# Performance work log

Measured on AMD Instinct MI355X. Metric: run time of the kernel, lower is better.

The kernel has to match this reference:

```python
import math
import jax
import jax.numpy as jnp
from jax import lax

D_MODEL = 1024
BATCH = 2
SEQ = 8192
DEPTH = 2

GRID_W = 64
CTX_LEN = 256
Q_BLOCK = 128
WINDOW = 128
BAND = Q_BLOCK + 2 * WINDOW
N_BRANCH = 4
N_MOD = 6
EPS = 1e-6
ROPE_THETA = 10000.0
NEG_INF = -1e30
HEAD_DIM = 64
DIFF_HEADS = 4
DIFF_QK_DIM = 64
DIFF_V_DIM = 2 * DIFF_QK_DIM
MLA_HEADS = 8
MLA_Q_LORA = 256
MLA_KV_LORA = 256
MLA_NOPE_DIM = 64
MLA_ROPE_DIM = 32
MLA_V_DIM = 64
GQA_HEADS = 8
GQA_KV_HEADS = 2
SWA_HEADS = 8
SWA_KV_HEADS = 2
BRANCH_WIDTH = 512
D_FF = 2816
SPLIT_WIDTHS = (
    DIFF_HEADS * 2 * DIFF_QK_DIM,
    DIFF_HEADS * 2 * DIFF_QK_DIM,
    DIFF_HEADS * DIFF_V_DIM,
    MLA_Q_LORA,
    MLA_KV_LORA + MLA_ROPE_DIM,
    GQA_HEADS * HEAD_DIM, GQA_KV_HEADS * HEAD_DIM, GQA_KV_HEADS * HEAD_DIM,
    SWA_HEADS * HEAD_DIM, SWA_KV_HEADS * HEAD_DIM, SWA_KV_HEADS * HEAD_DIM,
    N_BRANCH * D_MODEL,
)
IN_WIDTH = sum(SPLIT_WIDTHS)
f32 = jnp.float32


def rms_norm(x, gain=None):
    xf = x.astype(f32)
    y = xf * lax.rsqrt(jnp.mean(xf * xf, axis=-1, keepdims=True) + EPS)
    if gain is not None:
        y = y * gain.astype(f32)
    return y.astype(x.dtype)


def modulate(x, shift, scale):
    return rms_norm(x) * (1.0 + scale) + shift


def axial_rope_tables(row, col, rot_dim):
    axis_dim = rot_dim // 2
    inv = ROPE_THETA ** (-jnp.arange(0, axis_dim, 2, dtype=f32) / axis_dim)
    ang = jnp.concatenate([row[:, None].astype(f32) * inv, col[:, None].astype(f32) * inv], axis=-1)
    return jnp.cos(ang), jnp.sin(ang)


def rope_2d(x, cos, sin):
    xf = x.astype(f32).reshape(*x.shape[:-1], x.shape[-1] // 2, 2)
    x0, x1 = xf[..., 0], xf[..., 1]
    c, s = cos[:, None, :], sin[:, None, :]
    return jnp.stack([x0 * c - x1 * s, x0 * s + x1 * c], axis=-1).reshape(x.shape).astype(x.dtype)


def split_columns(z):
    out, start = [], 0
    for w in SPLIT_WIDTHS:
        out.append(z[..., start:start + w])
        start += w
    return out


def to_blocks(t):
    B, N = t.shape[:2]
    return jnp.moveaxis(t.reshape(B, N // Q_BLOCK, Q_BLOCK, *t.shape[2:]), 1, 0)


def from_blocks(t):
    nb, B = t.shape[:2]
    return jnp.moveaxis(t, 0, 1).reshape(B, nb * Q_BLOCK, *t.shape[3:])


def sweep_query_blocks(fn, q):
    return from_blocks(lax.map(fn, to_blocks(q)))


def window_band(x):
    B, N = x.shape[:2]
    xp = jnp.pad(x, [(0, 0), (WINDOW, WINDOW)] + [(0, 0)] * (x.ndim - 2))
    xb = xp.reshape(B, N // Q_BLOCK + 2, Q_BLOCK, *x.shape[2:])
    return jnp.concatenate([xb[:, :-2], xb[:, 1:-1], xb[:, 2:]], axis=2)


def gqa_attend(q, k, v, scale):
    s = jnp.einsum('bqhgd,bkhd->bhgqk', q, k).astype(f32) * scale
    p = jax.nn.softmax(s, axis=-1).astype(v.dtype)
    return jnp.einsum('bhgqk,bkhd->bqhgd', p, v)


def softmax_with_sink(s, sink):
    col = jnp.broadcast_to(sink.astype(f32)[None, :, :, None, None], s.shape[:-1] + (1,))
    return jax.nn.softmax(jnp.concatenate([col, s], axis=-1), axis=-1)[..., 1:]


def diff_attend(q, k, v, lam):
    s = jnp.einsum('bqhmd,bkhmd->bhmqk', q, k).astype(f32) * (DIFF_QK_DIM ** -0.5)
    p = jax.nn.softmax(s, axis=-1)
    pd = (p[:, :, 0] - lam * p[:, :, 1]).astype(v.dtype)
    return jnp.einsum('bhqk,bkhd->bqhd', pd, v)


def diff_attention(q, k, v, qc, kc, vc, lam_vec, subln, layer_idx, rope, with_ctx_out):
    H, d, dv = DIFF_HEADS, DIFF_QK_DIM, DIFF_V_DIM
    B, N, _ = q.shape
    L = kc.shape[1]
    lam_init = 0.8 - 0.6 * math.exp(-0.3 * layer_idx)
    lv = lam_vec.astype(f32)
    lam = jnp.exp(jnp.sum(lv[0] * lv[1])) - jnp.exp(jnp.sum(lv[2] * lv[3])) + lam_init
    qh = rope_2d(q.reshape(B, N, 2 * H, d), *rope).reshape(B, N, H, 2, d)
    kh = rope_2d(k.reshape(B, N, 2 * H, d), *rope).reshape(B, N, H, 2, d)
    kch = kc.reshape(B, L, H, 2, d)
    vch = vc.reshape(B, L, H, dv)
    k_all = jnp.concatenate([kch, kh], axis=1)
    v_all = jnp.concatenate([vch, v.reshape(B, N, H, dv)], axis=1)

    def finish(o):
        return (rms_norm(o, subln) * (1.0 - lam_init)).reshape(o.shape[0], o.shape[1], H * dv)

    out = finish(sweep_query_blocks(lambda qi: diff_attend(qi, k_all, v_all, lam), qh))
    out_c = None
    if with_ctx_out:
        out_c = finish(diff_attend(qc.reshape(B, L, H, 2, d), kch, vch, lam))
    return out, out_c


def mla_attention(dq, dkv, dqc, dkvc, q_norm, kv_norm, w_uq, w_ukv, rope, with_ctx_out):
    H, dn, dr, dv = MLA_HEADS, MLA_NOPE_DIM, MLA_ROPE_DIM, MLA_V_DIM
    scale = (dn + dr) ** -0.5

    def queries(t, rope):
        B, T, _ = t.shape
        q = (rms_norm(t, q_norm) @ w_uq).reshape(B, T, H, dn + dr)
        if rope is not None:
            q = jnp.concatenate([q[..., :dn], rope_2d(q[..., dn:], *rope)], axis=-1)
        return q[:, :, :, None, :]

    def keys_values(t, rope):
        B, T, _ = t.shape
        c_kv, k_rot = t[..., :MLA_KV_LORA], t[..., MLA_KV_LORA:]
        kv = (rms_norm(c_kv, kv_norm) @ w_ukv).reshape(B, T, H, dn + dv)
        k_rot = k_rot[:, :, None, :]
        if rope is not None:
            k_rot = rope_2d(k_rot, *rope)
        k = jnp.concatenate([kv[..., :dn], jnp.broadcast_to(k_rot, (B, T, H, dr))], axis=-1)
        return k, kv[..., dn:]

    B, N, _ = dq.shape
    L = dkvc.shape[1]
    k, v = keys_values(dkv, rope)
    kc, vc = keys_values(dkvc, None)
    k_all = jnp.concatenate([kc, k], axis=1)
    v_all = jnp.concatenate([vc, v], axis=1)
    out = sweep_query_blocks(lambda qi: gqa_attend(qi, k_all, v_all, scale), queries(dq, rope)).reshape(B, N, H * dv)
    out_c = None
    if with_ctx_out:
        out_c = gqa_attend(queries(dqc, None), kc, vc, scale).reshape(B, L, H * dv)
    return out, out_c


def grid_attention(q, k, v, qc, kc, vc, q_gain, k_gain, rope, with_ctx_out):
    H, Hkv, d = GQA_HEADS, GQA_KV_HEADS, HEAD_DIM
    G = H // Hkv
    scale = d ** -0.5
    B, N, _ = q.shape
    L = kc.shape[1]
    qh = rope_2d(rms_norm(q.reshape(B, N, H, d), q_gain), *rope).reshape(B, N, Hkv, G, d)
    kh = rope_2d(rms_norm(k.reshape(B, N, Hkv, d), k_gain), *rope)
    kch = rms_norm(kc.reshape(B, L, Hkv, d), k_gain)
    vch = vc.reshape(B, L, Hkv, d)
    k_all = jnp.concatenate([kch, kh], axis=1)
    v_all = jnp.concatenate([vch, v.reshape(B, N, Hkv, d)], axis=1)
    out = sweep_query_blocks(lambda qi: gqa_attend(qi, k_all, v_all, scale), qh).reshape(B, N, H * d)
    out_c = None
    if with_ctx_out:
        qch = rms_norm(qc.reshape(B, L, H, d), q_gain).reshape(B, L, Hkv, G, d)
        out_c = gqa_attend(qch, kch, vch, scale).reshape(B, L, H * d)
    return out, out_c


def window_attention(q, k, v, qc, kc, vc, sink, rope, with_ctx_out):
    H, Hkv, d = SWA_HEADS, SWA_KV_HEADS, HEAD_DIM
    G = H // Hkv
    scale = d ** -0.5
    B, N, _ = q.shape
    L = kc.shape[1]
    sink = sink.reshape(Hkv, G)
    qh = rope_2d(q.reshape(B, N, H, d), *rope).reshape(B, N, Hkv, G, d)
    kh = rope_2d(k.reshape(B, N, Hkv, d), *rope)
    kch = kc.reshape(B, L, Hkv, d)
    vch = vc.reshape(B, L, Hkv, d)
    kb = jnp.moveaxis(window_band(kh), 1, 0)
    vb = jnp.moveaxis(window_band(v.reshape(B, N, Hkv, d)), 1, 0)
    i_idx = jnp.arange(Q_BLOCK)[:, None]
    j_idx = jnp.arange(BAND)[None, :]

    def block(args):
        qi, ki, vi, n = args
        s_ctx = jnp.einsum('bqhgd,bkhd->bhgqk', qi, kch).astype(f32) * scale
        s_band = jnp.einsum('bqhgd,bkhd->bhgqk', qi, ki).astype(f32) * scale
        kpos = n * Q_BLOCK - WINDOW + j_idx
        valid = (jnp.abs(j_idx - WINDOW - i_idx) <= WINDOW) & (kpos >= 0) & (kpos < N)
        s_band = jnp.where(valid, s_band, NEG_INF)
        p = softmax_with_sink(jnp.concatenate([s_ctx, s_band], axis=-1), sink).astype(vi.dtype)
        return (jnp.einsum('bhgqk,bkhd->bqhgd', p[..., :L], vch)
                + jnp.einsum('bhgqk,bkhd->bqhgd', p[..., L:], vi))

    out = from_blocks(lax.map(block, (to_blocks(qh), kb, vb, jnp.arange(N // Q_BLOCK)))).reshape(B, N, H * d)
    out_c = None
    if with_ctx_out:
        s = jnp.einsum('bqhgd,bkhd->bhgqk', qc.reshape(B, L, Hkv, G, d), kch).astype(f32) * scale
        p = softmax_with_sink(s, sink).astype(vch.dtype)
        out_c = jnp.einsum('bhgqk,bkhd->bqhgd', p, vch).reshape(B, L, H * d)
    return out, out_c


def merge_branches(outs, g, w_branch, w_out):
    B, T, _ = g.shape
    y = jnp.einsum('btke,ked->btkd', jnp.stack(outs, axis=2), w_branch)
    gate = jax.nn.sigmoid(g.reshape(B, T, N_BRANCH, D_MODEL))
    return jnp.sum(gate * y, axis=2) @ w_out


def token_mixing(h, hc, lp, layer_idx, rope64, rope32, with_ctx_out):
    aq, ak, av, bq, bkv, cq, ck, cv, dq, dk, dv, g = split_columns(h @ lp['w_in'])
    aqc, akc, avc, bqc, bkvc, cqc, ckc, cvc, dqc, dkc, dvc, gc = split_columns(hc @ lp['w_in'])
    oa, oa_c = diff_attention(aq, ak, av, aqc, akc, avc, lp['diff_lambda'], lp['diff_subln'], layer_idx, rope64, with_ctx_out)
    ob, ob_c = mla_attention(bq, bkv, bqc, bkvc, lp['mla_q_norm'], lp['mla_kv_norm'], lp['mla_w_uq'], lp['mla_w_ukv'], rope32, with_ctx_out)
    oc, oc_c = grid_attention(cq, ck, cv, cqc, ckc, cvc, lp['gqa_q_norm'], lp['gqa_k_norm'], rope64, with_ctx_out)
    od, od_c = window_attention(dq, dk, dv, dqc, dkc, dvc, lp['swa_sink'], rope64, with_ctx_out)
    out = merge_branches([oa, ob, oc, od], g, lp['w_branch'], lp['w_out'])
    out_c = None
    if with_ctx_out:
        out_c = merge_branches([oa_c, ob_c, oc_c, od_c], gc, lp['w_branch'], lp['w_out'])
    return out, out_c


def conv_ffn(h, lp):
    u = h @ lp['ffn_w_up']
    T = u.shape[1]
    w = lp['ffn_conv_w']
    up = jnp.pad(u, ((0, 0), (1, 1), (0, 0)))
    u = up[:, :T] * w[0] + up[:, 1:T + 1] * w[1] + up[:, 2:] * w[2] + lp['ffn_conv_b']
    val, gate = jnp.split(u, 2, axis=-1)
    return (jax.nn.silu(gate) * val) @ lp['ffn_w_down']
# ... rest of the reference not shown
```

## Files before the change

### kernel.hip

```cpp
#include <hip/hip_runtime.h>
#include <hip/hip_cooperative_groups.h>
#include <cstdio>
#include <cstdint>
namespace cg = cooperative_groups;

#ifndef PROBE
#define PROBE 0
#endif
#ifndef MK_COOP
#define MK_COOP 1
#endif

typedef unsigned short bf16_t;
typedef short bf16x8 __attribute__((ext_vector_type(8)));
typedef short s16x4 __attribute__((ext_vector_type(4)));
typedef float f32x16 __attribute__((ext_vector_type(16)));
typedef float f32x4 __attribute__((ext_vector_type(4)));
typedef __bf16 bf16x2_t __attribute__((ext_vector_type(2)));
#define DI __device__ __forceinline__
struct Ctx { int tid, bid; };
#define MFMA(a, b, c) __builtin_amdgcn_mfma_f32_32x32x16_bf16((a), (b), (c), 0, 0, 0)

constexpr int R = 16896, RB = 8448, NMAIN = 8192, NCTX = 256, DM = 1024;
constexpr int LDS_BYTES = 139264;
// ... 117 lines not shown
        b[(s + 1) & 1][0] = *(const bf16x8*)(base + offB + co); b[(s + 1) & 1][1] = *(const bf16x8*)(base + offB + 4096 + co);
      }
#pragma unroll
      for (int fi = 0; fi < MF; ++fi) { acc[fi][0] = MFMA(a[s & 1][fi], b[s & 1][0], acc[fi][0]); acc[fi][1] = MFMA(a[s & 1][fi], b[s & 1][1], acc[fi][1]); }
    }
    __syncthreads();
    buf ^= 1;
  }
#undef GSTAGE
}
template <int MF>
DI void zero_acc(f32x16 (&acc)[MF][2]) {
#pragma unroll
  for (int a = 0; a < MF; ++a)
#pragma unroll
    for (int b = 0; b < 2; ++b)
#pragma unroll
      for (int i = 0; i < 16; ++i) acc[a][b][i] = 0.f;
}

DI int rowmap_win(int n) {
  if (n < 1536) return n;
  if (n < 1792) return 3072 + (n - 1536);
  if (n < 2048) return 3328 + (n - 1792);
  if (n < 2080) return 3584 + (n - 2048);
  if (n < 2592) return 1536 + (n - 2080);
  if (n < 2720) return 2048 + (n - 2592);
  if (n < 2848) return 2176 + (n - 2720);
  if (n < 3360) return 2304 + (n - 2848);
  if (n < 3488) return 2816 + (n - 3360);
  if (n < 3616) return 2944 + (n - 3488);
  return 3840 + (n - 3616);
}
DI int rowmap(int mode, int n) {
  switch (mode) {
    case 1: return rowmap_win(n);
    case 2: { int hd = n / 96, d = n - hd * 96; return d < 64 ? hd * 64 + d : 512 + hd * 32 + (d - 64); }
    case 3: { int hd = n >> 7, d = n & 127; return d < 64 ? hd * 64 + d : 512 + hd * 64 + (d - 64); }
    case 4: { if (n < 2816) return 128 * (n >> 6) + (n & 63); int f = n - 2816; return 128 * (f >> 6) + 64 + (f & 63); }
    default: return n;
  }
}
DI void convert_tile(const Ctx cx, const float* __restrict__ src, int N, bf16_t* __restrict__ dst, int ldd, int mode, const float* __restrict__ kscale, int kt, int nt, char* lds) {
  float* lf = (float*)lds;
  const int tid = cx.tid, k0 = kt * 64, n0 = nt * 64;
#pragma unroll
  for (int i = 0; i < 8; ++i) { int e = tid + 512 * i, kk = e >> 6, nn = e & 63; lf[kk * 65 + nn] = (n0 + nn < N) ? src[(size_t)(k0 + kk) * N + n0 + nn] : 0.f; }
  __syncthreads();
  const int nn = tid >> 3, kc = tid & 7;
  float v[8];
#pragma unroll
  for (int j = 0; j < 8; ++j) { v[j] = lf[(kc * 8 + j) * 65 + nn]; if (kscale) v[j] *= kscale[k0 + kc * 8 + j]; }
  uint4 o; o.x = pack2(v[0], v[1]); o.y = pack2(v[2], v[3]); o.z = pack2(v[4], v[5]); o.w = pack2(v[6], v[7]);
  if (n0 + nn < N) *(uint4*)(dst + (size_t)rowmap(mode, n0 + nn) * ldd + k0 + kc * 8) = o;
  __syncthreads();
}
DI void convert_mix(const Ctx cx, const Params& p, int l, char* lds) {
  const int NI = 1936 + 48 + 64 + 512 + 256 + 224;
  for (int it = cx.bid; it < NI; it += gridDim.x) {
    if (it < 1936) { convert_tile(cx, p.w_in + (size_t)l * 1024 * 7712, 7712, (bf16_t*)(p.ws + OFF_WIN), 1024, 1, nullptr, it / 121, it % 121, lds); continue; }
    int i = it - 1936;
    if (i < 48) { convert_tile(cx, p.mla_w_uq + (size_t)l * 256 * 768, 768, (bf16_t*)(p.ws + OFF_WUQ), 256, 2, p.mla_q_norm + l * 256, i / 12, i % 12, lds); continue; }
    i -= 48;
    if (i < 64) { convert_tile(cx, p.mla_w_ukv + (size_t)l * 256 * 1024, 1024, (bf16_t*)(p.ws + OFF_WUKV), 256, 3, p.mla_kv_norm + l * 256, i / 16, i % 16, lds); continue; }
    i -= 64;
    if (i < 512) { int k = i >> 7, j = i & 127; convert_tile(cx, p.w_branch + ((size_t)l * 4 + k) * 512 * 1024, 1024, (bf16_t*)(p.ws + OFF_WBR) + (size_t)k * 1024 * 512, 512, 0, nullptr, j / 16, j % 16, lds); continue; }
    i -= 512;
    if (i < 256) { convert_tile(cx, p.w_out + (size_t)l * 1024 * 1024, 1024, (bf16_t*)(p.ws + OFF_WOUT), 1024, 0, nullptr, i / 16, i % 16, lds); continue; }
    i -= 256;
    *(unsigned*)((bf16_t*)(p.ws + OFF_WIN) + (size_t)(3616 + i) * 1024 + cx.tid * 2) = 0u;
  }
}
DI void convert_ffn(const Ctx cx, const Params& p, int l, char* lds) {
  const int NI = 1408 + 704;
  for (int it = cx.bid; it < NI; it += gridDim.x) {
    if (it < 1408) { convert_tile(cx, p.ffn_w_up + (size_t)l * 1024 * 5632, 5632, (bf16_t*)(p.ws + OFF_WUP), 1024, 4, nullptr, it / 88, it % 88, lds); continue; }
    int i = it - 1408;
    convert_tile(cx, p.ffn_w_down + (size_t)l * 2816 * 1024, 1024, (bf16_t*)(p.ws + OFF_WDN), 2816, 0, nullptr, i / 16, i % 16, lds);
  }
}

DI void sincos_d(double ang, float& co, float& si) {
  const double TWO_PI = 6.283185307179586476925286766559;
  double k = rint(ang / TWO_PI);
  double r = ang - k * TWO_PI;
  double r2 = r * r, ts = r, tc = 1.0, s = r, c = 1.0;
  for (int i = 1; i <= 16; ++i) {
    tc *= -r2 / (double)((2 * i - 1) * (2 * i));
    ts *= -r2 / (double)((2 * i) * (2 * i + 1));
    c += tc; s += ts;
  }
  co = (float)c; si = (float)s;
}
DI void prep0(const Ctx cx, const Params& p, char* lds) {
  const int tid = cx.tid;
  if (cx.bid == 0 && tid < 64) ((int*)(p.ws + OFF_CTR))[tid] = 0;
  for (int idx = cx.bid * NTH + tid; idx < 128 * 16 + 128 * 8; idx += gridDim.x * NTH) {
    if (idx < 2048) {
      int pos = idx >> 4, i = idx & 15;
      double inv = 1.0; for (int j = 0; j < i; ++j) inv *= 0.5623413251903491;
      float co, si; sincos_d((double)pos * inv, co, si);
      ((float2*)(p.ws + OFF_T64))[idx] = make_float2(co, si);
    } else {
      int e = idx - 2048, pos = e >> 3, i = e & 7;
      double inv = 1.0; for (int j = 0; j < i; ++j) inv *= 0.31622776601683794;
      float co, si; sincos_d((double)pos * inv, co, si);
      ((float2*)(p.ws + OFF_T32))[e] = make_float2(co, si);
    }
  }
  float* sl = (float*)lds;
  for (int it = cx.bid; it < 192; it += gridDim.x) {
    int l = it / 96, r = it % 96, cc = r >> 3, kc = r & 7;
    __syncthreads();
    if (tid < 128) {
      int k = kc * 128 + tid;
      sl[tid] = silu_f(p.c[k]); sl[128 + tid] = silu_f(p.c[1024 + k]); sl[256 + tid] = silu_f(p.c_ctx[k]);
    }
    __syncthreads();
    const int col = cc * NTH + tid;
    const float* w = p.w_mod + ((size_t)l * 1024 + kc * 128) * 6144 + col;
    float a0 = 0.f, a1 = 0.f, a2 = 0.f;
#pragma unroll 8
    for (int k = 0; k < 128; ++k) { float wv = w[(size_t)k * 6144]; a0 += sl[k] * wv; a1 += sl[128 + k] * wv; a2 += sl[256 + k] * wv; }
    float* mp = (float*)(p.ws + OFF_MODP) + (size_t)((l * 8 + kc) * 3) * 6144 + col;
    mp[0] = a0; mp[6144] = a1; mp[2 * 6144] = a2;
  }
  __syncthreads();
  convert_mix(cx, p, 0, lds);
}

DI float mod_from_partials(const Params& p, int l, int v, int idx) {
  const float* mp = (const float*)(p.ws + OFF_MODP) + (size_t)(l * 8 * 3 + v) * 6144 + idx;
  float s = p.b_mod[l * 6144 + idx];
#pragma unroll
  for (int k = 0; k < 8; ++k) s += mp[(size_t)k * 3 * 6144];
  return s;
}
DI void norm_phase(const Ctx cx, const Params& p, int l, int which, bool from_inputs, bool partials, bool skip_ctx, char* lds) {
  const int tid = cx.tid, lane = tid & 63, wave = tid >> 6;
  float* ms = (float*)lds;
  const int sh = which ? 3 : 0;
  for (int e = tid; e < 6144; e += NTH) {
    int v = e >> 11, r = e & 2047, idx = (sh + (r >> 10)) * 1024 + (r & 1023);
    ms[e] = partials ? mod_from_partials(p, l, v, idx) : ((const float*)(p.ws + OFF_MODV))[(size_t)(l * 3 + v) * 6144 + idx];
  }
  if (partials) {
    for (int e = cx.bid * NTH + tid; e < 2 * 3 * 6144; e += gridDim.x * NTH) {
      int ll = e / (3 * 6144), r = e % (3 * 6144), v = r / 6144, idx = r % 6144;
      ((float*)(p.ws + OFF_MODV))[e] = mod_from_partials(p, ll, v, idx);
    }
  }
  __syncthreads();
  bf16_t* H = (bf16_t*)(p.ws + OFF_H);
  const int rstride = (int)gridDim.x * 8;
  for (int r0 = cx.bid * 8 + wave; r0 < R; r0 += 2 * rstride) {
    const int r1 = r0 + rstride;
    const int v0 = variant_of(r0), v1 = r1 < R ? variant_of(r1) : 2;
    const bool on0 = !(skip_ctx && v0 == 2), on1 = (r1 < R) && !(skip_ctx && v1 == 2);
    float4 xa[4], xb[4];
    if (on0) { const float* xr = x_row_src(p, from_inputs, r0);
#pragma unroll
      for (int i = 0; i < 4; ++i) xa[i] = *(const float4*)(xr + i * 256 + lane * 4); }
    if (on1) { const float* xr = x_row_src(p, from_inputs, r1);
#pragma unroll
      for (int i = 0; i < 4; ++i) xb[i] = *(const float4*)(xr + i * 256 + lane * 4); }
#pragma unroll
    for (int rr = 0; rr < 2; ++rr) {
      if (!(rr == 0 ? on0 : on1)) continue;
      const int r = rr == 0 ? r0 : r1, v = rr == 0 ? v0 : v1;
      float4 xv[4]; float ss = 0.f;
#pragma unroll
      for (int i = 0; i < 4; ++i) { xv[i] = rr == 0 ? xa[i] : xb[i]; ss += xv[i].x * xv[i].x + xv[i].y * xv[i].y + xv[i].z * xv[i].z + xv[i].w * xv[i].w; }
      ss = wave_sum(ss);
      const float rstd = rsqrtf(ss * (1.f / 1024.f) + EPS);
      const float* shp = ms + v * 2048; const float* scp = shp + 1024;
#pragma unroll
      for (int i = 0; i < 4; ++i) {
        int c = i * 256 + lane * 4;
        float y0 = xv[i].x * rstd * (1.f + scp[c]) + shp[c], y1 = xv[i].y * rstd * (1.f + scp[c + 1]) + shp[c + 1];
        float y2 = xv[i].z * rstd * (1.f + scp[c + 2]) + shp[c + 2], y3 = xv[i].w * rstd * (1.f + scp[c + 3]) + shp[c + 3];
        uint2 o; o.x = pack2(y0, y1); o.y = pack2(y2, y3);
        *(uint2*)(H + (size_t)r * 1024 + c) = o;
      }
    }
  }
  __syncthreads();
}

struct TokInfo { int r, b, pp, trow, tcol; bool is_main; };
DI TokInfo tok_info(int r) { TokInfo t; t.r = r; t.b = r >= RB ? 1 : 0; t.pp = r - t.b * RB; t.is_main = t.pp >= NCTX; int n = t.pp - NCTX; t.trow = (n >> 6) & 127; t.tcol = n & 63; return t; }

DI void epi_qk64(const f32x16& a0, const f32x16& a1, const TokInfo& t, int h, const float* __restrict__ gain, bool rope, float scale,
                 bf16_t* __restrict__ dst, int ld, int col, const float2* __restrict__ T64) {
  float v[2][16];
#pragma unroll
  for (int i = 0; i < 16; ++i) { v[0][i] = a0[i]; v[1][i] = a1[i]; }
  if (gain) {
    float ss = 0.f;
#pragma unroll
    for (int i = 0; i < 16; ++i) ss += v[0][i] * v[0][i] + v[1][i] * v[1][i];
    ss = swap_sum(ss);
    const float rstd = rsqrtf(ss * (1.f / 64.f) + EPS);
#pragma unroll
    for (int fi = 0; fi < 2; ++fi)
#pragma unroll
      for (int i = 0; i < 16; ++i) v[fi][i] *= rstd * gain[fi * 32 + 8 * (i >> 2) + 4 * h + (i & 3)];
  }
  if (rope && t.is_main) {
#pragma unroll
    for (int fi = 0; fi < 2; ++fi) {
      const float2* tb = T64 + (fi == 0 ? t.trow : t.tcol) * 16;
#pragma unroll
      for (int g = 0; g < 4; ++g)
#pragma unroll
        for (int jj = 0; jj < 2; ++jj) {
          float2 cs = tb[4 * g + 2 * h + jj];
          float x0 = v[fi][4 * g + 2 * jj], x1 = v[fi][4 * g + 2 * jj + 1];
          v[fi][4 * g + 2 * jj] = x0 * cs.x - x1 * cs.y;
          v[fi][4 * g + 2 * jj + 1] = x0 * cs.y + x1 * cs.x;
        }
    }
  }
  bf16_t* d = dst + (size_t)t.r * ld + col + 4 * h;
#pragma unroll
  for (int fi = 0; fi < 2; ++fi)
#pragma unroll
    for (int g = 0; g < 4; ++g) {
      uint2 o; o.x = pack2(v[fi][4 * g] * scale, v[fi][4 * g + 1] * scale); o.y = pack2(v[fi][4 * g + 2] * scale, v[fi][4 * g + 3] * scale);
      *(uint2*)(d + fi * 32 + 8 * g) = o;
    }
}
DI void epi_vt(const f32x16& a0, const f32x16& a1, const TokInfo& t, int h, bf16_t* __restrict__ VT, int nh, int head, int dv, int d0, float scale) {
  bf16_t* d = VT + ((size_t)(t.b * nh + head) * dv + d0 + 4 * h) * RB + t.pp;
#pragma unroll
  for (int i = 0; i < 16; ++i) {
    int f = 8 * (i >> 2) + (i & 3);
    d[(size_t)f * RB] = (bf16_t)(pack2(a0[i] * scale, 0.f) & 0xffff);
    d[(size_t)(32 + f) * RB] = (bf16_t)(pack2(a1[i] * scale, 0.f) & 0xffff);
  }
}
DI void epi_plain(const f32x16& a0, const f32x16& a1, const TokInfo& t, int h, bf16_t* __restrict__ dst, int ld, int col, float scale) {
  bf16_t* d = dst + (size_t)t.r * ld + col + 4 * h;
#pragma unroll
  for (int g = 0; g < 4; ++g) {
    uint2 o; o.x = pack2(a0[4 * g] * scale, a0[4 * g + 1] * scale); o.y = pack2(a0[4 * g + 2] * scale, a0[4 * g + 3] * scale);
    *(uint2*)(d + 8 * g) = o;
    uint2 q; q.x = pack2(a1[4 * g] * scale, a1[4 * g + 1] * scale); q.y = pack2(a1[4 * g + 2] * scale, a1[4 * g + 3] * scale);
    *(uint2*)(d + 32 + 8 * g) = q;
  }
}

DI void gemm_in_phase(const Ctx cx, const Params& p, int l, char* lds, int skip_epi = 0) {
  const int tid = cx.tid, lane = tid & 63, wave = tid >> 6, wm = wave >> 2, wn = wave & 3, l31 = lane & 31, h = lane >> 5;
  const bf16_t* W = (const bf16_t*)(p.ws + OFF_WIN);
  const bf16_t* H = (const bf16_t*)(p.ws + OFF_H);
  const float2* T64 = (const float2*)(p.ws + OFF_T64);
  const float2* T32 = (const float2*)(p.ws + OFF_T32);
  const float qs64 = 0.125f * LOG2E;
  XCD_ITEMS_BEGIN(66, 15)
    const int tt = tti;
    f32x16 acc[4][2]; zero_acc<4>(acc);
    gemm_core<4>(cx, W + (size_t)ft * 256 * 1024, 1024, H, 1024, tt * 256, 0, R - 1, 1024, acc, lds);
    if (skip_epi) { if (acc[0][0][0] == 12345.678f && acc[1][1][3] == 1.f && acc[2][0][5] == 2.f && acc[3][1][7] == 3.f) ((float*)(p.ws + OFF_CTR))[40] = 1.f; continue; }
#pragma unroll
    for (int gi = 0; gi < 2; ++gi) {
    const int fb = ft * 256 + wm * 128 + gi * 64;
#pragma unroll
    for (int ti = 0; ti < 2; ++ti) {
      const TokInfo t = tok_info(tt * 256 + wn * 64 + ti * 32 + l31);
      const f32x16& a0 = acc[2 * gi][ti]; const f32x16& a1 = acc[2 * gi + 1][ti];
      if (fb < 512) epi_qk64(a0, a1, t, h, nullptr, true, qs64, (bf16_t*)(p.ws + OFF_QA), 512, fb, T64);
      else if (fb < 1024) epi_qk64(a0, a1, t, h, nullptr, true, 1.f, (bf16_t*)(p.ws + OFF_KA), 512, fb - 512, T64);
      else if (fb < 1536) epi_vt(a0, a1, t, h, (bf16_t*)(p.ws + OFF_VA), 4, (fb - 1024) >> 7, 128, (fb - 1024) & 127, 1.f);
      else if (fb < 2048) epi_qk64(a0, a1, t, h, p.gqa_q_norm + l * 64, true, qs64, (bf16_t*)(p.ws + OFF_QC), 512, fb - 1536, T64);
      else if (fb < 2176) epi_qk64(a0, a1, t, h, p.gqa_k_norm + l * 64, true, 1.f, (bf16_t*)(p.ws + OFF_KC), 128, fb - 2048, T64);
      else if (fb < 2304) epi_vt(a0, a1, t, h, (bf16_t*)(p.ws + OFF_VC), 2, (fb - 2176) >> 6, 64, 0, 1.f);
      else if (fb < 2816) epi_qk64(a0, a1, t, h, nullptr, true, qs64, (bf16_t*)(p.ws + OFF_QD), 512, fb - 2304, T64);
      else if (fb < 2944) epi_qk64(a0, a1, t, h, nullptr, true, 1.f, (bf16_t*)(p.ws + OFF_KD), 128, fb - 2816, T64);
      else if (fb < 3072) epi_vt(a0, a1, t, h, (bf16_t*)(p.ws + OFF_VD), 2, (fb - 2944) >> 6, 64, 0, 1.f);
      else if (fb < 3328) epi_plain(a0, a1, t, h, (bf16_t*)(p.ws + OFF_OB), 256, fb - 3072, 1.f);
      else if (fb < 3584) epi_plain(a0, a1, t, h, (bf16_t*)(p.ws + OFF_OB) + (size_t)R * 256, 256, fb - 3328, 1.f);
      else if (fb < 3648) {
        float v[16];
#pragma unroll
        for (int i = 0; i < 16; ++i) v[i] = a0[i];
        if (t.is_main) {
#pragma unroll
          for (int g = 0; g < 4; ++g)
#pragma unroll
            for (int jj = 0; jj < 2; ++jj) {
              float2 cs = g < 2 ? T32[t.trow * 8 + 4 * g + 2 * h + jj] : T32[t.tcol * 8 + 4 * (g - 2) + 2 * h + jj];
              float x0 = v[4 * g + 2 * jj], x1 = v[4 * g + 2 * jj + 1];
              v[4 * g + 2 * jj] = x0 * cs.x - x1 * cs.y; v[4 * g + 2 * jj + 1] = x0 * cs.y + x1 * cs.x;
            }
        }
        bf16_t* d = (bf16_t*)(p.ws + OFF_KB) + (size_t)t.r * 768 + 64 + 4 * h;
#pragma unroll
        for (int g = 0; g < 4; ++g) {
          uint2 o; o.x = pack2(v[4 * g], v[4 * g + 1]); o.y = pack2(v[4 * g + 2], v[4 * g + 3]);
#pragma unroll
          for (int hd = 0; hd < 8; ++hd) *(uint2*)(d + hd * 96 + 8 * g) = o;
        }
      }
    }
    }
  XCD_ITEMS_END
}

DI void gemm_mla_phase(const Ctx cx, const Params& p, char* lds) {
  const int tid = cx.tid, lane = tid & 63, wave = tid >> 6, wm = wave >> 2, wn = wave & 3, l31 = lane & 31, h = lane >> 5;
  const float2* T32 = (const float2*)(p.ws + OFF_T32);
  float* rs = (float*)(lds + LDS_MISC);
  const float qs96 = 0.10206207261596577f * LOG2E;
  XCD_ITEMS_BEGIN(66, 7)
    const int tt = tti, fti = ft;
    const bool isq = fti < 3;
    const int ft2 = isq ? fti : fti - 3;
    const bf16_t* X = (const bf16_t*)(p.ws + OFF_OB) + (isq ? 0 : (size_t)R * 256);
    const bf16_t* W = (const bf16_t*)(p.ws + (isq ? OFF_WUQ : OFF_WUKV)) + (size_t)ft2 * 256 * 256;
    {
      const int row = tid >> 1, half = tid & 1;
      const bf16_t* xr = X + (size_t)(tt * 256 + row) * 256 + half * 128;
      float ss = 0.f;
#pragma unroll
      for (int i = 0; i < 16; ++i) {
        uint4 u = *(const uint4*)(xr + i * 8);
        unsigned w4[4] = {u.x, u.y, u.z, u.w};
#pragma unroll
        for (int j = 0; j < 4; ++j) { float a = __uint_as_float(w4[j] << 16), b = __uint_as_float(w4[j] & 0xffff0000u); ss += a * a + b * b; }
      }
      ss += __shfl_xor(ss, 1);
      if (half == 0) rs[row] = rsqrtf(ss * (1.f / 256.f) + EPS);
    }
    f32x16 acc[4][2]; zero_acc<4>(acc);
    gemm_core<4>(cx, W, 256, X, 256, tt * 256, 0, R - 1, 256, acc, lds);
#pragma unroll
// ... 248 lines not shown
        for (int i = 0; i < 16; ++i) O[o][i] = 0.f;
      float m = -100.f, ls = 0.f;
      bf16x8 qf[6]; load_q<6>(qf, (const bf16_t*)(p.ws + OFF_QB) + (size_t)rq * 768 + head * 96, h);
      attn_core<96, 64, false>(cx, qf,
                               (const bf16_t*)(p.ws + OFF_KB) + (size_t)b * RB * 768 + head * 96, 768,
                               (const bf16_t*)(p.ws + OFF_VB) + (size_t)(b * 8 + head) * 64 * RB, nka, 0, 0, 0, m, ls, O, lds);
      const float inv = 1.f / ls;
#pragma unroll
      for (int o = 0; o < 2; ++o)
#pragma unroll
        for (int i = 0; i < 16; ++i) O[o][i] *= inv;
      store_o<2>(O, (bf16_t*)(p.ws + OFF_OB) + (size_t)rq * 512 + head * 64, h);
    } else if (br == 2) {
      f32x16 O[2];
#pragma unroll
      for (int o = 0; o < 2; ++o)
#pragma unroll
        for (int i = 0; i < 16; ++i) O[o][i] = 0.f;
      float m = -100.f, ls = 0.f;
      const int kvh = head >> 2;
      bf16x8 qf[4]; load_q<4>(qf, (const bf16_t*)(p.ws + OFF_QC) + (size_t)rq * 512 + head * 64, h);
      attn_core<64, 64, false>(cx, qf,
                               (const bf16_t*)(p.ws + OFF_KC) + (size_t)b * RB * 128 + kvh * 64, 128,
                               (const bf16_t*)(p.ws + OFF_VC) + (size_t)(b * 2 + kvh) * 64 * RB, nka, 0, 0, 0, m, ls, O, lds);
      const float inv = 1.f / ls;
#pragma unroll
      for (int o = 0; o < 2; ++o)
#pragma unroll
        for (int i = 0; i < 16; ++i) O[o][i] *= inv;
      store_o<2>(O, (bf16_t*)(p.ws + OFF_QC) + (size_t)rq * 512 + head * 64, h);
    } else {
      f32x16 O[2];
#pragma unroll
      for (int o = 0; o < 2; ++o)
#pragma unroll
        for (int i = 0; i < 16; ++i) O[o][i] = 0.f;
      float m = p.swa_sink[l * 8 + head] * LOG2E, ls = 1.f;
      const int kvh = head >> 2;
      int tb0 = 0, nb = 0;
      if (!isctx) {
        int lo = max(2 * qt - 1, 0) * 128, hi = min(2 * qt + 3, 64) * 128;
        tb0 = 4 + (lo >> 6); nb = (hi - lo) >> 6;
      }
      bf16x8 qf[4]; load_q<4>(qf, (const bf16_t*)(p.ws + OFF_QD) + (size_t)rq * 512 + head * 64, h);
      attn_core<64, 64, true>(cx, qf,
                              (const bf16_t*)(p.ws + OFF_KD) + (size_t)b * RB * 128 + kvh * 64, 128,
                              (const bf16_t*)(p.ws + OFF_VD) + (size_t)(b * 2 + kvh) * 64 * RB, 4, tb0, nb, qt * 256 + wave * 32 + l31, m, ls, O, lds);
      const float inv = 1.f / ls;
#pragma unroll
      for (int o = 0; o < 2; ++o)
#pragma unroll
        for (int i = 0; i < 16; ++i) O[o][i] *= inv;
      store_o<2>(O, (bf16_t*)(p.ws + OFF_QD) + (size_t)rq * 512 + head * 64, h);
    }
  }
}

template <int MF>
DI void stage_tile(const Ctx cx, const f32x16 (&acc)[MF][2], float* U, int fbase_sub) {
  const int tid = cx.tid, lane = tid & 63, wave = tid >> 6, wn = wave & 3, l31 = lane & 31, h = lane >> 5;
#pragma unroll
  for (int ti = 0; ti < 2; ++ti)
#pragma unroll
    for (int fi = 0; fi < MF; ++fi)
#pragma unroll
      for (int g = 0; g < 4; ++g) {
        const int tokl = wn * 64 + ti * 32 + l31, fl = fbase_sub + fi * 32 + 8 * g + 4 * h;
        *(float4*)(U + tokl * 132 + fl) = make_float4(acc[fi][ti][4 * g], acc[fi][ti][4 * g + 1], acc[fi][ti][4 * g + 2], acc[fi][ti][4 * g + 3]);
      }
}
DI void merge_phase(const Ctx cx, const Params& p, int l, char* lds) {
  const int tid = cx.tid, wave = tid >> 6, wm = wave >> 2;
  const int fc = tid & 31, tr = tid >> 5;
  const bf16_t* H = (const bf16_t*)(p.ws + OFF_H);
  float* U = (float*)lds;
  const int ntt = l == 0 ? 66 : 64;
  XCD_ITEMS_BEGIN(ntt, 8)
    const int tt = tt_of(l, tti);
    float4 tot[16];
#pragma unroll
    for (int i = 0; i < 16; ++i) tot[i] = make_float4(0.f, 0.f, 0.f, 0.f);
#pragma unroll 1
    for (int k = 0; k < 4; ++k) {
      bf16_t* Mrow = (bf16_t*)(p.ws + OFF_M) + (size_t)(tt * 256 + tr) * 1024 + ft * 128 + 4 * fc;
      {
        f32x16 acc[2][2]; zero_acc<2>(acc);
        gemm_core<2>(cx, (const bf16_t*)(p.ws + OFF_WIN) + (size_t)(3840 + k * 1024 + ft * 128) * 1024, 1024, H, 1024, tt * 256, 0, R - 1, 1024, acc, lds);
        stage_tile<2>(cx, acc, U, wm * 64);
      }
      __syncthreads();
#pragma unroll
      for (int i = 0; i < 16; ++i) {
        const float4 u = *(const float4*)(U + (i * 16 + tr) * 132 + 4 * fc);
        uint2 g; g.x = pack2(sigmoid_f(u.x), sigmoid_f(u.y)); g.y = pack2(sigmoid_f(u.z), sigmoid_f(u.w));
        *(uint2*)(Mrow + (size_t)i * 16 * 1024) = g;
      }
      __syncthreads();
      {
        f32x16 acc[2][2]; zero_acc<2>(acc);
        const size_t xo = k == 0 ? OFF_QA : (k == 1 ? OFF_OB : (k == 2 ? OFF_QC : OFF_QD));
        gemm_core<2>(cx, (const bf16_t*)(p.ws + OFF_WBR) + (size_t)(k * 1024 + ft * 128) * 512, 512, (const bf16_t*)(p.ws + xo), 512, tt * 256, 0, R - 1, 512, acc, lds);
        stage_tile<2>(cx, acc, U, wm * 64);
      }
      __syncthreads();
#pragma unroll
      for (int i = 0; i < 16; ++i) {
        const float4 u = *(const float4*)(U + (i * 16 + tr) * 132 + 4 * fc);
        const uint2 g = *(const uint2*)(Mrow + (size_t)i * 16 * 1024);
        tot[i].x += __uint_as_float(g.x << 16) * u.x; tot[i].y += __uint_as_float(g.x & 0xffff0000u) * u.y;
        tot[i].z += __uint_as_float(g.y << 16) * u.z; tot[i].w += __uint_as_float(g.y & 0xffff0000u) * u.w;
      }
      __syncthreads();
    }
    bf16_t* M = (bf16_t*)(p.ws + OFF_M);
#pragma unroll
    for (int i = 0; i < 16; ++i) {
      uint2 o; o.x = pack2(tot[i].x, tot[i].y); o.y = pack2(tot[i].z, tot[i].w);
      *(uint2*)(M + (size_t)(tt * 256 + i * 16 + tr) * 1024 + ft * 128 + 4 * fc) = o;
    }
  XCD_ITEMS_END
}

template <int MF>
DI void resid_item(const Ctx cx, const Params& p, const float* modv, const bf16_t* W, int K, const bf16_t* X, bool from_inputs, int tt, int fbase, char* lds, int skip_epi) {
  constexpr int FH = MF == 4 ? 2 : 1, FW = MF == 4 ? 128 : 64 * MF;
  constexpr int LPR = FW / 4, RPP = 512 / LPR, NP = 256 / RPP;
  const int tid = cx.tid, wave = tid >> 6, wm = wave >> 2;
  const int fc = tid & (LPR - 1), tr = tid / LPR;
  float* U = (float*)lds;
  f32x16 acc[MF][2]; zero_acc<MF>(acc);
  gemm_core<MF>(cx, W + (size_t)fbase * K, K, X, K, tt * 256, 0, R - 1, K, acc, lds);
  if (skip_epi) { if (acc[0][0][0] == 12345.678f && acc[0][1][3] == 1.f) ((float*)(p.ws + OFF_CTR))[40] = 1.f; return; }
  const float* mv = modv + variant_of(tt * 256) * 6144;
#pragma unroll 1
  for (int fh = 0; fh < FH; ++fh) {
    if (MF == 4) { if (wm == fh) stage_tile<MF>(cx, acc, U, 0); }
    else stage_tile<MF>(cx, acc, U, wm * 32 * MF);
    __syncthreads();
    const int f = fbase + fh * 128 + 4 * fc;
    const float4 mm = *(const float4*)(mv + f);
    const float* xs0 = x_row_src(p, from_inputs, tt * 256) + (size_t)tr * 1024 + f;
    float* xd0 = x_row_dst(p, tt * 256) + (size_t)tr * 1024 + f;
    const float* up = U + tr * 132 + 4 * fc;
#pragma unroll 1
    for (int i4 = 0; i4 < NP / 4; ++i4) {
      float4 xo[4];
#pragma unroll
      for (int j = 0; j < 4; ++j) xo[j] = *(const float4*)(xs0 + (size_t)(i4 * 4 + j) * RPP * 1024);
#pragma unroll
      for (int j = 0; j < 4; ++j) {
        const float4 u = *(const float4*)(up + (i4 * 4 + j) * RPP * 132);
        float4 o = xo[j];
        o.x += mm.x * u.x; o.y += mm.y * u.y; o.z += mm.z * u.z; o.w += mm.w * u.w;
        *(float4*)(xd0 + (size_t)(i4 * 4 + j) * RPP * 1024) = o;
      }
    }
    __syncthreads();
  }
}
DI void resid_gemm_phase(const Ctx cx, const Params& p, int l, const bf16_t* W, int K, const bf16_t* X, int midx, bool from_inputs, char* lds, int skip_epi = 0) {
  const float* modv = (const float*)(p.ws + OFF_MODV) + (size_t)l * 3 * 6144 + midx * 1024;
  XCD_ITEMS_BEGIN(64, 4)
    resid_item<4>(cx, p, modv, W, K, X, from_inputs, tt_of(1, tti), ft * 256, lds, skip_epi);
  XCD_ITEMS_END
  if (l == 0)
    for (int q = cx.bid; q < 32; q += (int)gridDim.x) resid_item<1>(cx, p, modv, W, K, X, from_inputs, (q >> 4) ? 33 : 0, (q & 15) * 64, lds, skip_epi);
}

DI void ffn_up_phase(const Ctx cx, const Params& p, int l, char* lds) {
  const int tid = cx.tid, lane = tid & 63, wave = tid >> 6, wm = wave >> 2, wn = wave & 3, l31 = lane & 31, h = lane >> 5;
  const bf16_t* H = (const bf16_t*)(p.ws + OFF_H);
  const bf16_t* W = (const bf16_t*)(p.ws + OFF_WUP);
  bf16_t* ACT = (bf16_t*)(p.ws + OFF_ACT);
  float* U = (float*)lds;
  const int ntk = l == 0 ? 68 : 66;
  const float* cw = p.ffn_conv_w + (size_t)l * 3 * 5632;
  const float* cb = p.ffn_conv_b + (size_t)l * 5632;
  XCD_ITEMS_BEGIN(ntk, 22)
    const int tk = tti;
    int rs, len, ti_; bool isctx = false;
    if (l == 0) { int b = tk / 34, i = tk % 34; if (i < 1) { rs = b * RB; len = NCTX; ti_ = 0; isctx = true; } else { rs = b * RB + NCTX; len = NMAIN; ti_ = i - 1; } }
    else { int b = tk / 33; rs = b * RB + NCTX; len = NMAIN; ti_ = tk % 33; }
    const int q0 = isctx ? 0 : 254 * ti_ - 1;
    f32x16 acc[4][2]; zero_acc<4>(acc);
    gemm_core<4, true>(cx, W + (size_t)ft * 256 * 1024, 1024, H, 1024, rs + q0, rs, rs + len - 1, 1024, acc, lds);
#pragma unroll 1
    for (int fh = 0; fh < 2; ++fh) {
      if (wm == fh) {
#pragma unroll
        for (int ti = 0; ti < 2; ++ti)
#pragma unroll
          for (int fi = 0; fi < 4; ++fi)
#pragma unroll
            for (int g = 0; g < 4; ++g) {
              const int tokl = wn * 64 + ti * 32 + l31, fl = fi * 32 + 8 * g + 4 * h;
              *(float4*)(U + tokl * 132 + fl) = make_float4(acc[fi][ti][4 * g], acc[fi][ti][4 * g + 1], acc[fi][ti][4 * g + 2], acc[fi][ti][4 * g + 3]);
            }
      }
      __syncthreads();
      {
        const int j = tid & 63, c = tid >> 6;
        const int fv = ft * 128 + fh * 64 + j, fg = 2816 + fv;
        const float wv0 = cw[fv], wv1 = cw[5632 + fv], wv2 = cw[2 * 5632 + fv], bv = cb[fv];
        const float wg0 = cw[fg], wg1 = cw[5632 + fg], wg2 = cw[2 * 5632 + fg], bg = cb[fg];
        const int t0 = (isctx ? 0 : 1) + 32 * c, t1 = min(t0 + 32, isctx ? 256 : 255);
        float pv = (q0 + t0 - 1 >= 0) ? U[(t0 - 1) * 132 + j] : 0.f, pg = (q0 + t0 - 1 >= 0) ? U[(t0 - 1) * 132 + 64 + j] : 0.f;
        float cv = U[t0 * 132 + j], cgt = U[t0 * 132 + 64 + j];
        for (int t = t0; t < t1; ++t) {
          const int q = q0 + t;
          if (q >= len) break;
          float nv = (q + 1 < len) ? U[(t + 1) * 132 + j] : 0.f, ng = (q + 1 < len) ? U[(t + 1) * 132 + 64 + j] : 0.f;
          float val = wv0 * pv + wv1 * cv + wv2 * nv + bv;
          float gat = wg0 * pg + wg1 * cgt + wg2 * ng + bg;
          float a = silu_f(gat) * val;
          ACT[(size_t)(rs + q) * 2816 + fv] = (bf16_t)(pack2(a, 0.f) & 0xffff);
          pv = cv; pg = cgt; cv = nv; cgt = ng;
        }
      }
      __syncthreads();
    }
  XCD_ITEMS_END
}

DI void final_phase(const Ctx cx, const Params& p) {
  const int tid = cx.tid, lane = tid & 63, wave = tid >> 6;
  const int rstride = (int)gridDim.x * 8;
  for (int r0 = cx.bid * 8 + wave; r0 < 2 * NMAIN; r0 += 2 * rstride) {
    const int r1 = r0 + rstride; const bool on1 = r1 < 2 * NMAIN;
    float4 xa[4], xb[4];
#pragma unroll
    for (int i = 0; i < 4; ++i) xa[i] = *(const float4*)(p.out + (size_t)r0 * DM + i * 256 + lane * 4);
    if (on1) {
#pragma unroll
      for (int i = 0; i < 4; ++i) xb[i] = *(const float4*)(p.out + (size_t)r1 * DM + i * 256 + lane * 4);
    }
#pragma unroll
    for (int rr = 0; rr < 2; ++rr) {
      if (rr == 1 && !on1) continue;
      float* xr = p.out + (size_t)(rr == 0 ? r0 : r1) * DM;
      float4 xv[4]; float ss = 0.f;
#pragma unroll
      for (int i = 0; i < 4; ++i) { xv[i] = rr == 0 ? xa[i] : xb[i]; ss += xv[i].x * xv[i].x + xv[i].y * xv[i].y + xv[i].z * xv[i].z + xv[i].w * xv[i].w; }
      ss = wave_sum(ss);
      const float rstd = rsqrtf(ss * (1.f / 1024.f) + EPS);
#pragma unroll
      for (int i = 0; i < 4; ++i) {
        float4 g = *(const float4*)(p.final_norm + i * 256 + lane * 4);
        float4 o = make_float4(xv[i].x * rstd * g.x, xv[i].y * rstd * g.y, xv[i].z * rstd * g.z, xv[i].w * rstd * g.w);
        *(float4*)(xr + i * 256 + lane * 4) = o;
      }
    }
  }
}

#define XB_TMO      128
#define XB_XCNT(j)  (256  + 64 * (j))
#define XB_XSUB(j)  (1280 + 64 * (j))
#define XB_XGEN(j)  (2304 + 64 * (j))
#define XB_TOP      3328
#define XB_TOPGEN   3392
#define XCD_BAR_WORDS 3456
#define XB_SPIN_CAP (1u << 20)
#define LAS __attribute__((address_space(3)))
DI unsigned xb_ld(unsigned* p)              { return __hip_atomic_load(p, __ATOMIC_RELAXED, __HIP_MEMORY_SCOPE_AGENT); }
DI unsigned xb_add(unsigned* p, unsigned v) { return __hip_atomic_fetch_add(p, v, __ATOMIC_RELAXED, __HIP_MEMORY_SCOPE_AGENT); }
DI unsigned xb_xcc_id() { return (unsigned)__builtin_amdgcn_s_getreg((3 << 11) | 20) & 0xFu; }
#define XB_SPIN(cond, bar) do { unsigned _sp = 0; while (cond) { __builtin_amdgcn_s_sleep(1); \
    if ((++_sp & 255u) == 0u) { if (xb_ld(&(bar)[XB_TMO])) break; if (_sp > XB_SPIN_CAP) { atomicAdd(&(bar)[XB_TMO], 1u); break; } } } } while (0)
struct XcdBarrier { unsigned* bar; unsigned x; volatile LAS unsigned* st; };
DI XcdBarrier xcd_barrier_post(unsigned* bar, volatile LAS unsigned* st) {
  XcdBarrier b; b.bar = bar; b.x = xb_xcc_id(); b.st = st;
  if (threadIdx.x == 0) (void)xb_add(&bar[XB_XCNT(b.x)], 1u);
  return b;
}
DI void xcd_barrier_complete(unsigned* bar, unsigned x, unsigned& nloc, unsigned& nx) {
  const unsigned G = gridDim.x * gridDim.y * gridDim.z;
  unsigned sum, cnt, mine, sp = 0u;
  for (;;) {
    sum = 0u; cnt = 0u; mine = 0u;
#pragma unroll
    for (unsigned j = 0; j < 16; ++j) { const unsigned c = xb_ld(&bar[XB_XCNT(j)]); sum += c; cnt += (c > 0u) ? 1u : 0u; mine = (j == x) ? c : mine; }
    if (sum == G) break;
    __builtin_amdgcn_s_sleep(1);
    if ((++sp & 255u) == 0u) { if (xb_ld(&bar[XB_TMO])) break; if (sp > XB_SPIN_CAP) { atomicAdd(&bar[XB_TMO], 1u); break; } }
  }
  nloc = mine > 0u ? mine : 1u; nx = cnt > 0u ? cnt : 1u;
}
DI void xcd_barrier(const XcdBarrier& b, const int tid) {
  asm volatile("s_waitcnt vmcnt(0)" ::: "memory");
  __syncthreads();
  if (tid == 0) {
    unsigned* bar = b.bar;
    __builtin_amdgcn_s_waitcnt(0);
    unsigned nloc = b.st[0], nx = b.st[1];
    if (nloc == 0u) { xcd_barrier_complete(bar, b.x, nloc, nx); b.st[0] = nloc; b.st[1] = nx; }
    const unsigned old = xb_add(&bar[XB_XSUB(b.x)], 1u);
    const unsigned gen = old / nloc;
    if (old + 1u == (gen + 1u) * nloc) {
      __builtin_amdgcn_fence(__ATOMIC_RELEASE, "agent");
      asm volatile("s_waitcnt vmcnt(0)" ::: "memory");
      const unsigned og = xb_add(&bar[XB_TOP], 1u);
      const unsigned tg = og / nx;
      if (og + 1u == (tg + 1u) * nx) xb_add(&bar[XB_TOPGEN], 1u);
      else XB_SPIN(xb_ld(&bar[XB_TOPGEN]) == tg, bar);
      __builtin_amdgcn_fence(__ATOMIC_ACQUIRE, "agent");
      xb_add(&bar[XB_XGEN(b.x)], 1u);
      asm volatile("s_waitcnt vmcnt(0)" ::: "memory");
    } else {
      XB_SPIN(xb_ld(&bar[XB_XGEN(b.x)]) == gen, bar);
      __builtin_amdgcn_fence(__ATOMIC_ACQUIRE, "agent");
      asm volatile("s_waitcnt vmcnt(0)" ::: "memory");
    }
  }
  __syncthreads();
}

constexpr int NPHASES = 20;
DI void run_phase(const Ctx cx, const Params& p, int ph, char* lds, int slot_add = 0) {
  if (ph == 0) { prep0(cx, p, lds); return; }
  if (ph == NPHASES - 1) { final_phase(cx, p); return; }
  const int l = (ph - 1) / 9, s = (ph - 1) % 9;
  switch (s) {
    case 0: if (l == 1) convert_mix(cx, p, 1, lds); norm_phase(cx, p, l, 0, l == 0, l == 0, false, lds); break;
    case 1: gemm_in_phase(cx, p, l, lds, slot_add >= 100); break;
    case 2: gemm_mla_phase(cx, p, lds); break;
    case 3: attn_phase(cx, p, l, l + slot_add, lds); break;
    case 4: merge_phase(cx, p, l, lds); break;
    case 5: resid_gemm_phase(cx, p, l, (const bf16_t*)(p.ws + OFF_WOUT), 1024, (const bf16_t*)(p.ws + OFF_M), 2, l == 0, lds, slot_add >= 100); break;
    case 6: convert_ffn(cx, p, l, lds); norm_phase(cx, p, l, 1, false, false, l == 1, lds); break;
    case 7: ffn_up_phase(cx, p, l, lds); break;
    case 8: resid_gemm_phase(cx, p, l, (const bf16_t*)(p.ws + OFF_WDN), 2816, (const bf16_t*)(p.ws + OFF_ACT), 5, false, lds); break;
  }
}

__global__ void __launch_bounds__(512, 2) mega(Params p, int ph_lo, int ph_hi) {
  extern __shared__ __attribute__((aligned(16))) char lds[];
  __shared__ uint4 xb_words;
  if (threadIdx.x == 0) xb_words = make_uint4(0u, 0u, 0u, 0u);
  __syncthreads();
  const XcdBarrier xb = xcd_barrier_post((unsigned*)(p.ws + OFF_BAR), (volatile LAS unsigned*)&xb_words);
#define GRID_SYNC(PH) do { if ((PH) == 0) cg::this_grid().sync(); else xcd_barrier(xb, cx.tid); } while (0)
#define STEP(PH) if (ph_lo <= (PH) && (PH) < ph_hi) { \
    Ctx cx; cx.tid = __builtin_amdgcn_workitem_id_x(); cx.bid = __builtin_amdgcn_workgroup_id_x(); \
    asm volatile("" : "+v"(cx.tid)); asm volatile("" : "+v"(cx.bid)); cx.bid = __builtin_amdgcn_readfirstlane(cx.bid); \
    Params q = p; int zoff = 0; asm volatile("" : "+v"(zoff)); zoff = __builtin_amdgcn_readfirstlane(zoff); q.ws = p.ws + (size_t)(unsigned)zoff; \
    run_phase(cx, q, (PH), lds); \
    if ((PH) + 1 < ph_hi) GRID_SYNC(PH); }
#define RSTEP(PH, SA) { Ctx cx; cx.tid = __builtin_amdgcn_workitem_id_x(); cx.bid = __builtin_amdgcn_workgroup_id_x(); \
    asm volatile("" : "+v"(cx.tid)); asm volatile("" : "+v"(cx.bid)); cx.bid = __builtin_amdgcn_readfirstlane(cx.bid); \
    Params q = p; int zoff = 0; asm volatile("" : "+v"(zoff)); zoff = __builtin_amdgcn_readfirstlane(zoff); q.ws = p.ws + (size_t)(unsigned)zoff; \
    int sa_ = (SA); asm volatile("" : "+v"(sa_)); sa_ = __builtin_amdgcn_readfirstlane(sa_); run_phase(cx, q, (PH), lds, sa_); xcd_barrier(xb, cx.tid); }
#if PROBE == 0
  STEP(0) STEP(1) STEP(2) STEP(3) STEP(4) STEP(5) STEP(6) STEP(7) STEP(8) STEP(9)
#elif PROBE == 1
  STEP(0) STEP(1) STEP(2) RSTEP(2, 0) STEP(3) STEP(4) STEP(5) STEP(6) STEP(7) STEP(8) STEP(9)
#elif PROBE == 2
  STEP(0) STEP(1) STEP(2) STEP(3) STEP(4) RSTEP(2, 0) RSTEP(3, 0) RSTEP(4, 2) STEP(5) STEP(6) STEP(7) STEP(8) STEP(9)
#elif PROBE == 3
  STEP(0) STEP(1) STEP(2) STEP(3) STEP(4) STEP(5) RSTEP(5, 0) STEP(6) STEP(7) STEP(8) STEP(9)
#elif PROBE == 7
  STEP(0) RSTEP(0, 0) STEP(1) STEP(2) STEP(3) STEP(4) STEP(5) STEP(6) STEP(7) STEP(8) STEP(9)
#elif PROBE == 8
  STEP(0) STEP(1) STEP(2) STEP(3) STEP(4) STEP(5) STEP(6) STEP(7) RSTEP(7, 0) STEP(8) STEP(9)
#elif PROBE == 9
  STEP(0) STEP(1) RSTEP(1, 0) STEP(2) STEP(3) RSTEP(3, 0) STEP(4) STEP(5) STEP(6) STEP(7) STEP(8) STEP(9)
#elif PROBE == 10
  STEP(0) STEP(1) STEP(2) RSTEP(2, 100) STEP(3) STEP(4) STEP(5) STEP(6) RSTEP(6, 100) STEP(7) STEP(8) STEP(9)
#elif PROBE == 5
  STEP(0) STEP(1) STEP(2) STEP(3) STEP(4) STEP(5) STEP(6) RSTEP(6, 0) STEP(7) STEP(8) STEP(9)
#elif PROBE == 6
  STEP(0) STEP(1) STEP(2) STEP(3) STEP(4) STEP(5) STEP(6) STEP(7) STEP(8) RSTEP(8, 0) STEP(9)
#elif PROBE == 4
  STEP(0) RSTEP(0, 0) STEP(1) RSTEP(1, 0) STEP(2) STEP(3) RSTEP(3, 0) STEP(4) STEP(5) STEP(6) STEP(7) RSTEP(7, 0) STEP(8) STEP(9)
#endif
  STEP(10) STEP(11) STEP(12) STEP(13) STEP(14) STEP(15) STEP(16) STEP(17) STEP(18) STEP(19)
}

extern "C" void kernel_launch(void* const* d_in, const int* in_sizes, int n_in, void* d_out, int out_size, void* d_ws, size_t ws_size, hipStream_t stream) {
  static int grid_blocks = 0;
  if (!grid_blocks) {
    hipFuncSetAttribute((const void*)mega, hipFuncAttributeMaxDynamicSharedMemorySize, LDS_BYTES);
    int dev = 0, cus = 0, per_cu = 0;
    hipGetDevice(&dev);
    hipDeviceGetAttribute(&cus, hipDeviceAttributeMultiprocessorCount, dev);
    hipOccupancyMaxActiveBlocksPerMultiprocessor(&per_cu, mega, NTH, LDS_BYTES);
    if (per_cu > 1) per_cu = 1;
    if (per_cu < 1) per_cu = 1;
    grid_blocks = cus * per_cu;
    if (ws_size < WS_NEED) fprintf(stderr, "workspace too small: %zu < %zu\n", ws_size, (size_t)WS_NEED);
  }
  Params p{};
  const float* const* in = (const float* const*)d_in;
  p.x = in[0]; p.c = in[1]; p.ctx = in[2]; p.c_ctx = in[3]; p.w_mod = in[4]; p.b_mod = in[5]; p.w_in = in[6]; p.diff_lambda = in[7];
  p.diff_subln = in[8]; p.mla_q_norm = in[9]; p.mla_kv_norm = in[10]; p.mla_w_uq = in[11]; p.mla_w_ukv = in[12]; p.gqa_q_norm = in[13];
  p.gqa_k_norm = in[14]; p.swa_sink = in[15]; p.w_branch = in[16]; p.w_out = in[17]; p.ffn_w_up = in[18]; p.ffn_conv_w = in[19];
  p.ffn_conv_b = in[20]; p.ffn_w_down = in[21]; p.final_norm = in[22];
  p.out = (float*)d_out; p.ws = (char*)d_ws;
#if MK_COOP
  hipMemsetAsync((char*)d_ws + OFF_BAR, 0, XCD_BAR_WORDS * sizeof(unsigned), stream);
  int lo = 0, hi = NPHASES;
  void* args[] = {&p, &lo, &hi};
  hipError_t e = hipLaunchCooperativeKernel((const void*)mega, dim3(grid_blocks), dim3(NTH), args, LDS_BYTES, stream);
  if (e != hipSuccess) fprintf(stderr, "cooperative launch failed: %s (grid %d)\n", hipGetErrorString(e), grid_blocks);
#else
  for (int ph = 0; ph < NPHASES; ++ph) hipLaunchKernelGGL(mega, dim3(grid_blocks), dim3(NTH), LDS_BYTES, stream, p, ph, ph + 1);
#endif
// ... 2 lines not shown
```

Baseline: 5.220 ms.

## Simplify norm loops to one row per wave and use nontemporal stores

Result: no change. 5.179 ms (-0.8%).

```diff
diff --git a/kernel.hip b/kernel.hip
--- a/kernel.hip
+++ b/kernel.hip
@@ -293,36 +293,23 @@
   }
   __syncthreads();
   bf16_t* H = (bf16_t*)(p.ws + OFF_H);
-  const int rstride = (int)gridDim.x * 8;
-  for (int r0 = cx.bid * 8 + wave; r0 < R; r0 += 2 * rstride) {
-    const int r1 = r0 + rstride;
-    const int v0 = variant_of(r0), v1 = r1 < R ? variant_of(r1) : 2;
-    const bool on0 = !(skip_ctx && v0 == 2), on1 = (r1 < R) && !(skip_ctx && v1 == 2);
-    float4 xa[4], xb[4];
-    if (on0) { const float* xr = x_row_src(p, from_inputs, r0);
-#pragma unroll
-      for (int i = 0; i < 4; ++i) xa[i] = *(const float4*)(xr + i * 256 + lane * 4); }
-    if (on1) { const float* xr = x_row_src(p, from_inputs, r1);
-#pragma unroll
-      for (int i = 0; i < 4; ++i) xb[i] = *(const float4*)(xr + i * 256 + lane * 4); }
-#pragma unroll
-    for (int rr = 0; rr < 2; ++rr) {
-      if (!(rr == 0 ? on0 : on1)) continue;
-      const int r = rr == 0 ? r0 : r1, v = rr == 0 ? v0 : v1;
-      float4 xv[4]; float ss = 0.f;
-#pragma unroll
-      for (int i = 0; i < 4; ++i) { xv[i] = rr == 0 ? xa[i] : xb[i]; ss += xv[i].x * xv[i].x + xv[i].y * xv[i].y + xv[i].z * xv[i].z + xv[i].w * xv[i].w; }
-      ss = wave_sum(ss);
-      const float rstd = rsqrtf(ss * (1.f / 1024.f) + EPS);
-      const float* shp = ms + v * 2048; const float* scp = shp + 1024;
-#pragma unroll
-      for (int i = 0; i < 4; ++i) {
-        int c = i * 256 + lane * 4;
-        float y0 = xv[i].x * rstd * (1.f + scp[c]) + shp[c], y1 = xv[i].y * rstd * (1.f + scp[c + 1]) + shp[c + 1];
-        float y2 = xv[i].z * rstd * (1.f + scp[c + 2]) + shp[c + 2], y3 = xv[i].w * rstd * (1.f + scp[c + 3]) + shp[c + 3];
-        uint2 o; o.x = pack2(y0, y1); o.y = pack2(y2, y3);
-        *(uint2*)(H + (size_t)r * 1024 + c) = o;
-      }
+  for (int r = cx.bid * 8 + wave; r < R; r += gridDim.x * 8) {
+    const int v = variant_of(r);
+    if (skip_ctx && v == 2) continue;
+    const float* xr = x_row_src(p, from_inputs, r);
+    float4 xv[4]; float ss = 0.f;
+#pragma unroll
+    for (int i = 0; i < 4; ++i) { xv[i] = *(const float4*)(xr + i * 256 + lane * 4); ss += xv[i].x * xv[i].x + xv[i].y * xv[i].y + xv[i].z * xv[i].z + xv[i].w * xv[i].w; }
+    ss = wave_sum(ss);
+    const float rstd = rsqrtf(ss * (1.f / 1024.f) + EPS);
+    const float* shp = ms + v * 2048; const float* scp = shp + 1024;
+#pragma unroll
+    for (int i = 0; i < 4; ++i) {
+      int c = i * 256 + lane * 4;
+      float y0 = xv[i].x * rstd * (1.f + scp[c]) + shp[c], y1 = xv[i].y * rstd * (1.f + scp[c + 1]) + shp[c + 1];
+      float y2 = xv[i].z * rstd * (1.f + scp[c + 2]) + shp[c + 2], y3 = xv[i].w * rstd * (1.f + scp[c + 3]) + shp[c + 3];
+      uint2 o; o.x = pack2(y0, y1); o.y = pack2(y2, y3);
+      *(uint2*)(H + (size_t)r * 1024 + c) = o;
     }
   }
   __syncthreads();
@@ -877,7 +864,7 @@
         const float4 u = *(const float4*)(up + (i4 * 4 + j) * RPP * 132);
         float4 o = xo[j];
         o.x += mm.x * u.x; o.y += mm.y * u.y; o.z += mm.z * u.z; o.w += mm.w * u.w;
-        *(float4*)(xd0 + (size_t)(i4 * 4 + j) * RPP * 1024) = o;
+        { float* xq_ = xd0 + (size_t)(i4 * 4 + j) * RPP * 1024; __builtin_nontemporal_store(o.x, xq_); __builtin_nontemporal_store(o.y, xq_ + 1); __builtin_nontemporal_store(o.z, xq_ + 2); __builtin_nontemporal_store(o.w, xq_ + 3); }
       }
     }
     __syncthreads();
@@ -938,7 +925,7 @@
           float val = wv0 * pv + wv1 * cv + wv2 * nv + bv;
           float gat = wg0 * pg + wg1 * cgt + wg2 * ng + bg;
           float a = silu_f(gat) * val;
-          ACT[(size_t)(rs + q) * 2816 + fv] = (bf16_t)(pack2(a, 0.f) & 0xffff);
+          __builtin_nontemporal_store((bf16_t)(pack2(a, 0.f) & 0xffff), &ACT[(size_t)(rs + q) * 2816 + fv]);
           pv = cv; pg = cgt; cv = nv; cgt = ng;
         }
       }
@@ -949,34 +936,22 @@
 
 DI void final_phase(const Ctx cx, const Params& p) {
   const int tid = cx.tid, lane = tid & 63, wave = tid >> 6;
-  const int rstride = (int)gridDim.x * 8;
-  for (int r0 = cx.bid * 8 + wave; r0 < 2 * NMAIN; r0 += 2 * rstride) {
-    const int r1 = r0 + rstride; const bool on1 = r1 < 2 * NMAIN;
-    float4 xa[4], xb[4];
-#pragma unroll
-    for (int i = 0; i < 4; ++i) xa[i] = *(const float4*)(p.out + (size_t)r0 * DM + i * 256 + lane * 4);
-    if (on1) {
-#pragma unroll
-      for (int i = 0; i < 4; ++i) xb[i] = *(const float4*)(p.out + (size_t)r1 * DM + i * 256 + lane * 4);
-    }
-#pragma unroll
-    for (int rr = 0; rr < 2; ++rr) {
-      if (rr == 1 && !on1) continue;
-      float* xr = p.out + (size_t)(rr == 0 ? r0 : r1) * DM;
-      float4 xv[4]; float ss = 0.f;
-#pragma unroll
-      for (int i = 0; i < 4; ++i) { xv[i] = rr == 0 ? xa[i] : xb[i]; ss += xv[i].x * xv[i].x + xv[i].y * xv[i].y + xv[i].z * xv[i].z + xv[i].w * xv[i].w; }
-      ss = wave_sum(ss);
-      const float rstd = rsqrtf(ss * (1.f / 1024.f) + EPS);
-#pragma unroll
-      for (int i = 0; i < 4; ++i) {
-        float4 g = *(const float4*)(p.final_norm + i * 256 + lane * 4);
-        float4 o = make_float4(xv[i].x * rstd * g.x, xv[i].y * rstd * g.y, xv[i].z * rstd * g.z, xv[i].w * rstd * g.w);
-        *(float4*)(xr + i * 256 + lane * 4) = o;
-      }
-    }
-  }
-}
+  for (int r = cx.bid * 8 + wave; r < 2 * NMAIN; r += gridDim.x * 8) {
+    float* xr = p.out + (size_t)r * DM;
+    float4 xv[4]; float ss = 0.f;
+#pragma unroll
+    for (int i = 0; i < 4; ++i) { xv[i] = *(const float4*)(xr + i * 256 + lane * 4); ss += xv[i].x * xv[i].x + xv[i].y * xv[i].y + xv[i].z * xv[i].z + xv[i].w * xv[i].w; }
+    ss = wave_sum(ss);
+    const float rstd = rsqrtf(ss * (1.f / 1024.f) + EPS);
+#pragma unroll
+    for (int i = 0; i < 4; ++i) {
+      float4 g = *(const float4*)(p.final_norm + i * 256 + lane * 4);
+      float4 o = make_float4(xv[i].x * rstd * g.x, xv[i].y * rstd * g.y, xv[i].z * rstd * g.z, xv[i].w * rstd * g.w);
+      *(float4*)(xr + i * 256 + lane * 4) = o;
+    }
+  }
+}
+
 
 #define XB_TMO      128
 #define XB_XCNT(j)  (256  + 64 * (j))
```
